# Performance work log

Measured on AMD Instinct MI355X. Metric: run time of the kernel, lower is better.

## Reference

```python
import math
import jax, jax.numpy as jnp
from jax import lax

D_MODEL = 1024
BATCH = 16
SEQ = 256
DEPTH = 4
DEC_BATCH = 2
DEC_SEQ = 1024
PAST_LEN = 256

GRID_W = 64
N_MIXERS = 4
HEAD_DIM = 64
N_HEADS = D_MODEL // HEAD_DIM
N_KV = N_HEADS // 4
GQA_GROUP = N_HEADS // N_KV
DIFF_HEADS = D_MODEL // (2 * HEAD_DIM)
POOL_WINDOWS = (2, 4, 8, 16)
POOL_GROUPS = len(POOL_WINDOWS)
POOL_CH = D_MODEL // POOL_GROUPS
WINDOW = 128
Q_BLOCK = 128
D_FF = ((8 * D_MODEL // 3 + 127) // 128) * 128
CONV_W = 3
ROPE_THETA = 10000.0
EPS = 1e-6
NEG = -1e30
N_POOL = (DEPTH + 3) // 4
N_GQA = (DEPTH + 2) // 4
N_DIFF = (DEPTH + 1) // 4
N_WIN = DEPTH // 4


F32 = jnp.float32


def rmsnorm(x, g):
    xf = x.astype(F32)
    y = xf * lax.rsqrt(jnp.mean(xf * xf, axis=-1, keepdims=True) + EPS)
    return (y * g.astype(F32)).astype(x.dtype)


def modulation(cvec, w_mod, b_mod):
    m = jax.nn.silu(cvec) @ w_mod + b_mod
    return jnp.split(m, 6, axis=-1)


def modulate(h, shift, scale):
    return h * (1 + scale) + shift


def rope_tables(S):
    rows = S // GRID_W
    row = jnp.repeat(jnp.arange(rows), GRID_W).astype(F32)
    col = jnp.tile(jnp.arange(GRID_W), rows).astype(F32)
    half = HEAD_DIM // 2
    inv = ROPE_THETA ** (-jnp.arange(0, half, 2, dtype=F32) / half)
    ang = jnp.stack([row[:, None] * inv, col[:, None] * inv], axis=1)
    return jnp.cos(ang), jnp.sin(ang)


def apply_rope(x, cos, sin):
    shp = x.shape
    xa = x.astype(F32).reshape(shp[:-1] + (2, 2, HEAD_DIM // 4))
    x1, x2 = xa[..., 0, :], xa[..., 1, :]
    bshape = (shp[1],) + (1,) * (x.ndim - 3) + (2, HEAD_DIM // 4)
    cs, sn = cos.reshape(bshape), sin.reshape(bshape)
    out = jnp.stack([x1 * cs - x2 * sn, x2 * cs + x1 * sn], axis=-2)
    return out.reshape(shp).astype(x.dtype)


def pool_mix(h, w_pool, scale):
    B, S, D = h.shape
    hf = h.astype(F32)
    cs = jnp.concatenate([jnp.zeros((B, 1, D), F32), jnp.cumsum(hf, axis=1)], axis=1)
    t = jnp.arange(S)
    outs = []
    for g, w in enumerate(POOL_WINDOWS):
        lo = jnp.clip(t - w // 2, 0, S)
        hi = jnp.clip(t - w // 2 + w, 0, S)
        sl = slice(g * POOL_CH, (g + 1) * POOL_CH)
        csg = cs[:, :, sl]
        cnt = (hi - lo).astype(F32)[None, :, None]
        pooled = (csg[:, hi] - csg[:, lo]) / cnt - hf[:, :, sl]
        outs.append(pooled.astype(h.dtype) @ w_pool[g])
    return jnp.concatenate(outs, axis=-1) * scale


def conv_ffn(h, w_in, conv_w, conv_b, w_out):
    u = h @ w_in
    up = jnp.pad(u, ((0, 0), (1, 1), (0, 0)))
    uc = up[:, :-2] * conv_w[0] + up[:, 1:-1] * conv_w[1] + up[:, 2:] * conv_w[2] + conv_b
    a, b = jnp.split(uc, 2, axis=-1)
    return (jax.nn.silu(a) * b) @ w_out


def gqa_proj(h, w_qkv, qn, kn):
    B, S, _ = h.shape
    qkv = h @ w_qkv
    nq, nk = N_HEADS * HEAD_DIM, N_KV * HEAD_DIM
    q = qkv[..., :nq].reshape(B, S, N_HEADS, HEAD_DIM)
    k = qkv[..., nq:nq + nk].reshape(B, S, N_KV, HEAD_DIM)
    v = qkv[..., nq + nk:].reshape(B, S, N_KV, HEAD_DIM)
    return rmsnorm(q, qn), rmsnorm(k, kn), v


def gqa_attend(q, k, v, sink=None):
    B, S, H, Dh = q.shape
    nb = S // Q_BLOCK
    qb = q.reshape(B, nb, Q_BLOCK, N_KV, GQA_GROUP, Dh).transpose(1, 0, 2, 3, 4, 5)
    scale = Dh ** -0.5

    def one(qblk):
        s = jnp.einsum('bqkgd,blkd->bkgql', qblk, k).astype(F32) * scale
        if sink is not None:
            col = jnp.broadcast_to(sink.astype(F32).reshape(1, N_KV, GQA_GROUP, 1, 1), s.shape[:-1] + (1,))
            p = jax.nn.softmax(jnp.concatenate([s, col], axis=-1), axis=-1)[..., :-1]
        else:
            p = jax.nn.softmax(s, axis=-1)
        return jnp.einsum('bkgql,blkd->bqkgd', p.astype(v.dtype), v)

    o = lax.map(one, qb)
    return o.transpose(1, 0, 2, 3, 4, 5).reshape(B, S, H * Dh)


def window_attend(q, k_lat, v_lat, k_ctx, v_ctx, sink):
    B, S, H, Dh = q.shape
    nb = S // Q_BLOCK
    scale = Dh ** -0.5

    def band(a):
        ap = jnp.pad(a, ((0, 0), (WINDOW, WINDOW), (0, 0), (0, 0)))
        ab = ap.reshape(B, nb + 2, Q_BLOCK, N_KV, Dh)
        return jnp.concatenate([ab[:, :-2], ab[:, 1:-1], ab[:, 2:]], axis=2)

    kw, vw = band(k_lat), band(v_lat)
    qb = q.reshape(B, nb, Q_BLOCK, N_KV, GQA_GROUP, Dh)
    s_loc = jnp.einsum('bnqkgd,bnlkd->bnkgql', qb, kw).astype(F32) * scale
    s_ctx = jnp.einsum('bnqkgd,blkd->bnkgql', qb, k_ctx).astype(F32) * scale
    qi = jnp.arange(Q_BLOCK)[:, None]
    kj = jnp.arange(3 * Q_BLOCK)[None, :]
    kpos = jnp.arange(nb)[:, None, None] * Q_BLOCK - Q_BLOCK + kj
    valid = (jnp.abs(kj - Q_BLOCK - qi) <= WINDOW)[None] & (kpos >= 0) & (kpos < S)
    s_loc = jnp.where(valid[None, :, None, None], s_loc, NEG)
    col = jnp.broadcast_to(sink.astype(F32).reshape(1, 1, N_KV, GQA_GROUP, 1, 1), s_loc.shape[:-1] + (1,))
    p = jax.nn.softmax(jnp.concatenate([s_loc, s_ctx, col], axis=-1), axis=-1)
    nl = 3 * Q_BLOCK
    p_loc = p[..., :nl].astype(v_lat.dtype)
    p_ctx = p[..., nl:-1].astype(v_lat.dtype)
    o = jnp.einsum('bnkgql,bnlkd->bnqkgd', p_loc, vw) + jnp.einsum('bnkgql,blkd->bnqkgd', p_ctx, v_ctx)
    return o.reshape(B, S, H * Dh)


def diff_proj(h, w_qkv, qn, kn):
    B, S, _ = h.shape
    qkv = h @ w_qkv
    q = qkv[..., :D_MODEL].reshape(B, S, DIFF_HEADS, 2, HEAD_DIM)
    k = qkv[..., D_MODEL:2 * D_MODEL].reshape(B, S, DIFF_HEADS, 2, HEAD_DIM)
    v = qkv[..., 2 * D_MODEL:].reshape(B, S, DIFF_HEADS, 2 * HEAD_DIM)
    return rmsnorm(q, qn), rmsnorm(k, kn), v


def diff_attend(q, k, v, lam):
    B, S, H, _, Dh = q.shape
    nb = S // Q_BLOCK
    qb = q.reshape(B, nb, Q_BLOCK, H, 2, Dh).transpose(1, 0, 2, 3, 4, 5)
    scale = Dh ** -0.5

    def one(qblk):
        s = jnp.einsum('bqhcd,blhcd->bhcql', qblk, k).astype(F32) * scale
        p = jax.nn.softmax(s, axis=-1)
        pd = p[:, :, 0] - lam * p[:, :, 1]
        return jnp.einsum('bhql,blhe->bqhe', pd.astype(v.dtype), v)

    o = lax.map(one, qb)
    return o.transpose(1, 0, 2, 3, 4).reshape(B, S, H, 2 * Dh)


def diff_lambda(lq1, lk1, lq2, lk2, lambda_init):
    return (jnp.exp(jnp.sum(lq1.astype(F32) * lk1.astype(F32)))
            - jnp.exp(jnp.sum(lq2.astype(F32) * lk2.astype(F32))) + lambda_init)


def diff_out(o, sub_g, lambda_init, w_o):
    B, S = o.shape[:2]
    o = rmsnorm(o, sub_g) * (1.0 - lambda_init)
    return o.reshape(B, S, D_MODEL) @ w_o


def setup_inputs(seed: int = 0) -> dict:
    key = jax.random.key(seed)
    ks = iter(jax.random.split(key, 64))
    nrm = lambda shape, s=1.0: jax.random.normal(next(ks), shape, F32) * s
    D, F = D_MODEL, D_FF
    return {
        "x_prompt": nrm((BATCH, SEQ, D)),
        "x_sample": nrm((DEC_BATCH, DEC_SEQ, D)),
        "cache_gqa_k": nrm((DEC_BATCH, N_GQA, PAST_LEN, N_KV, HEAD_DIM)),
        "cache_gqa_v": nrm((DEC_BATCH, N_GQA, PAST_LEN, N_KV, HEAD_DIM)),
        "cache_diff_k": nrm((DEC_BATCH, N_DIFF, PAST_LEN, DIFF_HEADS, 2, HEAD_DIM)),
        "cache_diff_v": nrm((DEC_BATCH, N_DIFF, PAST_LEN, DIFF_HEADS, 2 * HEAD_DIM)),
        "cache_win_k": nrm((DEC_BATCH, N_WIN, PAST_LEN, N_KV, HEAD_DIM)),
        "cache_win_v": nrm((DEC_BATCH, N_WIN, PAST_LEN, N_KV, HEAD_DIM)),
        "c": nrm((DEC_BATCH, D)),
        "c_ctx": nrm((D,)),
        "norm1_g": 1.0 + nrm((DEPTH, D), 0.05),
        "norm2_g": 1.0 + nrm((DEPTH, D), 0.05),
        "w_mod": nrm((DEPTH, D, 6 * D), 0.5 * D ** -0.5),
        "b_mod": nrm((DEPTH, 6 * D), 0.02),
        "ffn_w_in": nrm((DEPTH, D, 2 * F), D ** -0.5),
        "ffn_conv_w": nrm((DEPTH, CONV_W, 2 * F), CONV_W ** -0.5),
        "ffn_conv_b": nrm((DEPTH, 2 * F), 0.02),
        "ffn_w_out": nrm((DEPTH, F, D), F ** -0.5),
        "pool_w": nrm((N_POOL, POOL_GROUPS, POOL_CH, POOL_CH), POOL_CH ** -0.5),
        "pool_scale": 1.0 + nrm((N_POOL, D), 0.1),
        "gqa_w_qkv": nrm((N_GQA, D, (N_HEADS + 2 * N_KV) * HEAD_DIM), D ** -0.5),
        "gqa_q_norm": 1.0 + nrm((N_GQA, HEAD_DIM), 0.05),
        "gqa_k_norm": 1.0 + nrm((N_GQA, HEAD_DIM), 0.05),
        "gqa_w_o": nrm((N_GQA, N_HEADS * HEAD_DIM, D), (N_HEADS * HEAD_DIM) ** -0.5),
        "diff_w_qkv": nrm((N_DIFF, D, 3 * D), D ** -0.5),
        "diff_q_norm": 1.0 + nrm((N_DIFF, HEAD_DIM), 0.05),
        "diff_k_norm": 1.0 + nrm((N_DIFF, HEAD_DIM), 0.05),
        "diff_lambda_q1": nrm((N_DIFF, HEAD_DIM), 0.1),
        "diff_lambda_k1": nrm((N_DIFF, HEAD_DIM), 0.1),
        "diff_lambda_q2": nrm((N_DIFF, HEAD_DIM), 0.1),
        "diff_lambda_k2": nrm((N_DIFF, HEAD_DIM), 0.1),
        "diff_sub_norm": 1.0 + nrm((N_DIFF, 2 * HEAD_DIM), 0.05),
        "diff_w_o": nrm((N_DIFF, D, D), D ** -0.5),
        "win_w_qkv": nrm((N_WIN, D, (N_HEADS + 2 * N_KV) * HEAD_DIM), D ** -0.5),
        "win_q_norm": 1.0 + nrm((N_WIN, HEAD_DIM), 0.05),
        "win_k_norm": 1.0 + nrm((N_WIN, HEAD_DIM), 0.05),
        "win_sink": nrm((N_WIN, N_HEADS), 0.5),
        "win_w_o": nrm((N_WIN, N_HEADS * HEAD_DIM, D), (N_HEADS * HEAD_DIM) ** -0.5),
    }


def reference(x_prompt, x_sample, cache_gqa_k, cache_gqa_v, cache_diff_k, cache_diff_v,
              cache_win_k, cache_win_v, c, c_ctx, norm1_g, norm2_g, w_mod, b_mod,
              ffn_w_in, ffn_conv_w, ffn_conv_b, ffn_w_out, pool_w, pool_scale,
              gqa_w_qkv, gqa_q_norm, gqa_k_norm, gqa_w_o,
              diff_w_qkv, diff_q_norm, diff_k_norm, diff_lambda_q1, diff_lambda_k1,
              diff_lambda_q2, diff_lambda_k2, diff_sub_norm, diff_w_o,
              win_w_qkv, win_q_norm, win_k_norm, win_sink, win_w_o):
    xp, xs = x_prompt, x_sample
    cos, sin = rope_tables(xs.shape[1])
# ... rest of the reference not shown
```

## Files before the change

### kernel.hip

```cpp
#ifndef HOST_EMU
#include <hip/hip_runtime.h>
#include <hip/hip_cooperative_groups.h>
#include <cstdio>
#include <cstdint>
#include <cmath>
namespace cg = cooperative_groups;
#endif

#ifndef CFG_BATCH
#define CFG_BATCH 16
#endif
#ifndef FUSE_CONV
#define FUSE_CONV 0
#endif
#ifndef CFG_DFF
#define CFG_DFF 2816
#endif

namespace cfg {
constexpr int D = 1024, BATCH = CFG_BATCH, SEQ = 256, DEC_BATCH = 2, DEC_SEQ = 1024, PAST = 256;
constexpr int TCTX = BATCH * SEQ, TLAT = DEC_BATCH * DEC_SEQ, T = TCTX + TLAT;
constexpr int DFF = CFG_DFF, DFF2 = 2 * DFF;
constexpr int NCOND = 3, MODW = 6 * D;
constexpr float EPS = 1e-6f;
}
using namespace cfg;

typedef unsigned short bf16_t;
#ifdef HOST_EMU
static inline float bf2f(bf16_t v) { unsigned u = (unsigned)v << 16; float f; memcpy(&f, &u, 4); return f; }
static inline bf16_t f2bf(float f) { unsigned u; memcpy(&u, &f, 4); return (bf16_t)((u + 0x7fffu + ((u >> 16) & 1u)) >> 16); }
#else
__device__ __forceinline__ float bf2f(bf16_t v) { return __uint_as_float((unsigned)v << 16); }
__device__ __forceinline__ bf16_t f2bf(float f) { unsigned u = __float_as_uint(f); return (bf16_t)((u + 0x7fffu + ((u >> 16) & 1u)) >> 16); }
#endif

__device__ __forceinline__ int tok_cond(int t) { return t < TCTX ? 0 : 1 + (t - TCTX) / DEC_SEQ; }
__device__ __forceinline__ void tok_seq(int t, int& s0, int& L) {
  if (t < TCTX) { s0 = (t / SEQ) * SEQ; L = SEQ; } else { s0 = TCTX + ((t - TCTX) / DEC_SEQ) * DEC_SEQ; L = DEC_SEQ; }
}
__device__ __forceinline__ float silu_f(float x) { return x / (1.0f + expf(-x)); }

#ifdef HOST_EMU
static inline long opaque_tid() { return (long)blockIdx.x * blockDim.x + threadIdx.x; }
#else
__device__ __forceinline__ long opaque_tid() { int t = (int)(blockIdx.x * blockDim.x + threadIdx.x); asm volatile("" : "+v"(t)); return (long)t; }
#endif
#define GRID_STRIDE(idx, total) \
  for (long idx = opaque_tid(), _gs = (long)gridDim.x * blockDim.x; idx < (long)(total); idx += _gs)

__device__ void nk_copy_x(const float* xp, const float* xs, float* X) {
  GRID_STRIDE(i, (long)T * D) X[i] = i < (long)TCTX * D ? xp[i] : xs[i - (long)TCTX * D];
}

__device__ void nk_mod(const float* c, const float* c_ctx, const float* w_mod, const float* b_mod, float* MOD, int nlayer) {
  GRID_STRIDE(i, (long)nlayer * NCOND * MODW) {
    const int n = (int)(i % MODW), cd = (int)((i / MODW) % NCOND), l = (int)(i / ((long)MODW * NCOND));
    const float* cv = cd == 0 ? c_ctx : c + (cd - 1) * D;
    const float* w = w_mod + (long)l * D * MODW + n;
    float acc = 0.f;
    for (int k = 0; k < D; ++k) acc += silu_f(cv[k]) * w[(long)k * MODW];
    MOD[i] = acc + b_mod[(long)l * MODW + n];
  }
}

__device__ void nk_rope_table(float* ROPE) {
// ... 237 lines not shown
            for (int n = 0; n < 2; ++n) bv[bj][n] = bias ? *(const f32x4*)(bias + bcol0 + bj * HALF + 4 * n) : (f32x4){0.f, 0.f, 0.f, 0.f};
#pragma unroll
        for (int ai = 0; ai < 2; ++ai)
#pragma unroll
            for (int m = 0; m < 4; ++m) { bf16_t* rowp = base + (size_t)(row0 + ai * HALF + m * 16) * ldc + col0;
#pragma unroll
                for (int bj = 0; bj < 2; ++bj) { f32x4 v0 = acc[ai][bj][m][0] + bv[bj][0], v1 = acc[ai][bj][m][1] + bv[bj][1];
                    if (ACT == 1) { f32x2 a = gelu_pk((f32x2){v0[0], v0[1]}), b = gelu_pk((f32x2){v0[2], v0[3]}), c = gelu_pk((f32x2){v1[0], v1[1]}), d = gelu_pk((f32x2){v1[2], v1[3]});
                        v0 = (f32x4){a.x, a.y, b.x, b.y}; v1 = (f32x4){c.x, c.y, d.x, d.y}; }
                    v0 = v0 * sc; v1 = v1 * sc; u32x4 w; w.x = cvt_pk_bf16(v0[0], v0[1]); w.y = cvt_pk_bf16(v0[2], v0[3]); w.z = cvt_pk_bf16(v1[0], v1[1]); w.w = cvt_pk_bf16(v1[2], v1[3]);
                    *(u32x4*)(rowp + bj * HALF) = w; } }
    }
};

struct EpiRes {
    static constexpr bool PERM = false, AFTER_DRAIN = false;
    float* X; const float* Xin_c; const float* Xin_l; const float* MODl; int gate_chunk; const float* colscale; const float* pend; float* slab;
    __device__ __forceinline__ void operator()(const f32x4 (&acc)[2][2][4][2], const Unit& u, int wr, int wc, int fr, int fq) const {
        const int row0 = u.pm * BM + wr * 64 + fr, col0 = u.pn * BM + wc * 32 + 4 * fq;
        const int trow = u.pm * BM; const int cond = trow < TCTX ? 0 : 1 + (trow - TCTX) / DEC_SEQ;
        const float* gate = MODl + (size_t)cond * MODW + gate_chunk * D;
        f32x4 gv[2][2];
#pragma unroll
        for (int bj = 0; bj < 2; ++bj)
#pragma unroll
            for (int n = 0; n < 2; ++n) { gv[bj][n] = *(const f32x4*)(gate + col0 + bj * HALF + n * 16); if (colscale) gv[bj][n] = gv[bj][n] * *(const f32x4*)(colscale + col0 + bj * HALF + n * 16); }
        if (u.kh == 0) {
#pragma unroll
          for (int ai = 0; ai < 2; ++ai)
#pragma unroll
            for (int m = 0; m < 4; ++m) { const size_t off = (size_t)(row0 + ai * HALF + m * 16) * D + col0;
#pragma unroll
                for (int bj = 0; bj < 2; ++bj)
#pragma unroll
                    for (int n = 0; n < 2; ++n) { f32x4* p = (f32x4*)(X + off + bj * HALF + n * 16); f32x4 v = *(const f32x4*)((trow < TCTX ? Xin_c : Xin_l) + off + bj * HALF + n * 16) + gv[bj][n] * acc[ai][bj][m][n];
                        if (pend) v = v + *(const f32x4*)(pend + off + bj * HALF + n * 16);
                        *p = v; }
                asm volatile("" ::: "memory"); }
        } else {
#pragma unroll
          for (int ai = 0; ai < 2; ++ai)
#pragma unroll
            for (int m = 0; m < 4; ++m) { const size_t off = (size_t)(row0 + ai * HALF + m * 16) * D + col0;
#pragma unroll
                for (int bj = 0; bj < 2; ++bj)
#pragma unroll
                    for (int n = 0; n < 2; ++n) *(f32x4*)(slab + off + bj * HALF + n * 16) = gv[bj][n] * acc[ai][bj][m][n]; }
        }
    }
};

struct EpiConv {
    static constexpr bool PERM = true, AFTER_DRAIN = false;
    bf16_t* G; const float* cw; const float* cb; float* edgebuf; bf16_t* scr;
    __device__ __forceinline__ static void unpack8(const u32x4 r, float (&x)[8]) { x[0] = __uint_as_float(r.x << 16); x[1] = __uint_as_float(r.x & 0xffff0000u); x[2] = __uint_as_float(r.y << 16); x[3] = __uint_as_float(r.y & 0xffff0000u);
        x[4] = __uint_as_float(r.z << 16); x[5] = __uint_as_float(r.z & 0xffff0000u); x[6] = __uint_as_float(r.w << 16); x[7] = __uint_as_float(r.w & 0xffff0000u); }
    __device__ __forceinline__ void operator()(const f32x4 (&acc)[2][2][4][2], const Unit& u, int wr, int wc, int fr, int fq) const {
#pragma unroll
        for (int ai = 0; ai < 2; ++ai)
#pragma unroll
            for (int m = 0; m < 4; ++m) { bf16_t* rowp = scr + (size_t)(ai * HALF + wr * 64 + m * 16 + fr) * 256 + wc * 32 + 8 * fq;
#pragma unroll
                for (int bj = 0; bj < 2; ++bj) { const f32x4 v0 = acc[ai][bj][m][0], v1 = acc[ai][bj][m][1];
                    u32x4 w; w.x = cvt_pk_bf16(v0[0], v0[1]); w.y = cvt_pk_bf16(v0[2], v0[3]); w.z = cvt_pk_bf16(v1[0], v1[1]); w.w = cvt_pk_bf16(v1[2], v1[3]);
                    *(u32x4*)(rowp + bj * HALF) = w; } }
        __syncthreads();
        int tid = threadIdx.x; asm volatile("" : "+v"(tid));
        const int cg = tid & 15, rc = tid >> 4, r0 = rc * 8;
        u32x4 raw[2][10];
#pragma unroll
        for (int hf = 0; hf < 2; ++hf) { const bf16_t* base = scr + (size_t)r0 * 256 + hf * HALF + 8 * cg;
            raw[hf][0] = *(const u32x4*)(rc > 0 ? base - 256 : base);
#pragma unroll
            for (int k = 0; k < 8; ++k) raw[hf][k + 1] = *(const u32x4*)(base + k * 256);
            raw[hf][9] = *(const u32x4*)(rc < 31 ? base + 8 * 256 : base); }
        const int gcol = u.pn * 128 + 8 * cg;
        float w0[2][8], w1[2][8], w2[2][8], bb[2][8];
#pragma unroll
        for (int hf = 0; hf < 2; ++hf) { const int col = hf * DFF + gcol;
#pragma unroll
            for (int e = 0; e < 8; e += 4) { const f32x4 a0 = *(const f32x4*)(cw + col + e), a1 = *(const f32x4*)(cw + DFF2 + col + e), a2 = *(const f32x4*)(cw + 2 * DFF2 + col + e), a3 = *(const f32x4*)(cb + col + e);
#pragma unroll
                for (int q = 0; q < 4; ++q) { w0[hf][e + q] = a0[q]; w1[hf][e + q] = a1[q]; w2[hf][e + q] = a2[q]; bb[hf][e + q] = a3[q]; } } }
        if (rc == 0) { raw[0][0] = (u32x4){0u, 0u, 0u, 0u}; raw[1][0] = (u32x4){0u, 0u, 0u, 0u}; }
        if (rc == 31) { raw[0][9] = (u32x4){0u, 0u, 0u, 0u}; raw[1][9] = (u32x4){0u, 0u, 0u, 0u}; }
        if (u.pm * BM >= TCTX && (rc == 0 || rc == 31)) {
            float* eb = edgebuf + ((size_t)((u.pm - TCTX / BM) * (DFF / 128) + u.pn) * 4 + (rc == 0 ? 0 : 2)) * 256 + 8 * cg;
#pragma unroll
            for (int hf = 0; hf < 2; ++hf)
#pragma unroll
                for (int k = 0; k < 2; ++k) { float x[8]; unpack8(rc == 0 ? raw[hf][1 + k] : raw[hf][7 + k], x);
                    *(f32x4*)(eb + k * 256 + hf * 128) = (f32x4){x[0], x[1], x[2], x[3]}; *(f32x4*)(eb + k * 256 + hf * 128 + 4) = (f32x4){x[4], x[5], x[6], x[7]}; } }
        float up[2][8], uc[2][8], un[2][8];
        unpack8(raw[0][0], up[0]); unpack8(raw[1][0], up[1]); unpack8(raw[0][1], uc[0]); unpack8(raw[1][1], uc[1]);
        bf16_t* gp = G + (size_t)(u.pm * BM + r0) * DFF + gcol;
#pragma unroll
        for (int r = 0; r < 8; ++r) {
            unpack8(raw[0][r + 2], un[0]); unpack8(raw[1][r + 2], un[1]);
            u32x4 o; unsigned ow[4];
#pragma unroll
            for (int e = 0; e < 8; e += 2) { float y[2];
#pragma unroll
                for (int q = 0; q < 2; ++q) { const float a = uc[0][e + q] * w1[0][e + q] + bb[0][e + q] + up[0][e + q] * w0[0][e + q] + un[0][e + q] * w2[0][e + q];
                    const float b = uc[1][e + q] * w1[1][e + q] + bb[1][e + q] + up[1][e + q] * w0[1][e + q] + un[1][e + q] * w2[1][e + q];
                    y[q] = a / (1.0f + __expf(-a)) * b; }
                ow[e >> 1] = cvt_pk_bf16(y[0], y[1]); }
            o.x = ow[0]; o.y = ow[1]; o.z = ow[2]; o.w = ow[3];
            *(u32x4*)(gp + (size_t)r * DFF) = o;
#pragma unroll
            for (int hf = 0; hf < 2; ++hf)
#pragma unroll
                for (int e = 0; e < 8; ++e) { up[hf][e] = uc[hf][e]; uc[hf][e] = un[hf][e]; }
        }
    }
};

template <class Epi, class Sched, bool ALIGN_EPI = false, bool SP2 = false>
__device__ __forceinline__ void gemm_phase(PG8_LAS unsigned char* lds, const Gemm g, const Sched& S, const Epi& E) {
    int tid_ = threadIdx.x; asm volatile("" : "+v"(tid_));
    const int tid = tid_, wid = __builtin_amdgcn_readfirstlane(tid >> 6), lane = tid & 63, wr = wid >> 2, wc = wid & 3, fr = lane & 15, fq = lane >> 4;
    const int K = g.K / g.ksplit, nt = K / BK;
    unsigned voffA[2], voffB[2];
#pragma unroll
    for (int i = 0; i < 2; ++i) { int R, C; stage_rc(tid * 16 + i * 8192, R, C); const int Rb = Epi::PERM ? ((R & ~31) + perm32(R & 31)) : R;
        voffA[i] = (unsigned)(R * g.lda + C) * 2u; voffB[i] = (unsigned)(Rb * g.ldb + C) * 2u; }
    const size_t kstep = (size_t)(BK * 2);
    const size_t hstepA = (size_t)HALF * g.lda * 2, hstepB = (size_t)HALF * g.ldb * 2;
    const size_t tstepA = 2 * hstepA, tstepB = 2 * hstepB, pnstepA = (size_t)g.a_pn_step * 2, khstep = (size_t)K * 2;
    const unsigned ldsw = (unsigned)wid * 1024u;
    const int aoff = lds_byte(wr * 64 + fr, fq * 8), boff = lds_byte(wc * 32 + fr, fq * 8);
#define PG8_SA(b, h) (((b) * 2 + (h)) * HTB)
#define PG8_SB(b, h) ((4 + (b) * 2 + (h)) * HTB)
#define PG8_STAGE(bufoff, gbase, voff) do { _Pragma("unroll") for (int _i = 0; _i < 2; ++_i) \
        __builtin_amdgcn_global_load_lds((const unsigned*)((const char*)(gbase) + (voff)[_i]), (PG8_LAS unsigned*)(lds + (bufoff) + ldsw + _i * 8192), 16, 0, 0); } while (0)
#define PG8_LDA(dst, b, h) do { _Pragma("unroll") for (int m = 0; m < 4; ++m) _Pragma("unroll") for (int k = 0; k < 2; ++k) dst[m][k] = *(const PG8_LAS bf16x8*)(lds + PG8_SA(b, h) + aoff + m * 2048 + k * 1024); } while (0)
#define PG8_LDB(dst, b, h) do { _Pragma("unroll") for (int n = 0; n < 2; ++n) _Pragma("unroll") for (int k = 0; k < 2; ++k) dst[n][k] = *(const PG8_LAS bf16x8*)(lds + PG8_SB(b, h) + boff + n * 2048 + k * 1024); } while (0)
#define PG8_MMA(ai, bj, At, Bt) do { __builtin_amdgcn_s_setprio(1); _Pragma("unroll") for (int m = 0; m < 4; ++m) _Pragma("unroll") for (int n = 0; n < 2; ++n) _Pragma("unroll") for (int k = 0; k < 2; ++k) \
        acc[ai][bj][m][n] = __builtin_amdgcn_mfma_f32_16x16x32_bf16(Bt[n][k], At[m][k], acc[ai][bj][m][n], 0, 0, 0); __builtin_amdgcn_s_setprio(0); } while (0)
#define PG8_WAIT_V(n) asm volatile("s_waitcnt vmcnt(" #n ")" ::: "memory")
#define PG8_WAIT_L(n) asm volatile("s_waitcnt lgkmcnt(" #n ")" ::: "memory")
#define PG8_BAR __builtin_amdgcn_s_barrier()
#define PG8_SCHED __builtin_amdgcn_sched_barrier(0)
    Unit cur, nxt; int ui = 0;
    if (!S.next(0, cur)) return;
    f32x4 acc[2][2][4][2];
#pragma unroll
    for (int a = 0; a < 2; ++a)
#pragma unroll
        for (int b = 0; b < 2; ++b)
#pragma unroll
            for (int m = 0; m < 4; ++m)
#pragma unroll
                for (int n = 0; n < 2; ++n) acc[a][b][m][n] = (f32x4){0.f, 0.f, 0.f, 0.f};
    bf16x8 At[4][2], B0[2][2], B1[2][2];
    const char* cA = (const char*)g.A + (size_t)cur.pm * tstepA + (size_t)cur.pn * pnstepA + (size_t)cur.kh * khstep; const char* cB = (const char*)g.Bt + (size_t)cur.pn * tstepB + (size_t)cur.kh * khstep;
    S.a_ready(cur);
    if constexpr (SP2) {
        PG8_STAGE(PG8_SB(0, 0), cB, voffB); PG8_STAGE(PG8_SB(0, 1), cB + hstepB, voffB); PG8_STAGE(PG8_SA(0, 0), cA, voffA); PG8_STAGE(PG8_SA(0, 1), cA + hstepA, voffA);
        if (wr == 1) PG8_BAR;
        PG8_WAIT_V(2); PG8_BAR;
        PG8_STAGE(PG8_SB(1, 0), cB + kstep, voffB); PG8_STAGE(PG8_SA(1, 0), cA + kstep, voffA); PG8_STAGE(PG8_SB(1, 1), cB + hstepB + kstep, voffB);
        PG8_WAIT_V(6); PG8_BAR;
    } else {
        PG8_STAGE(PG8_SB(0, 0), cB, voffB); PG8_STAGE(PG8_SA(0, 0), cA, voffA); PG8_STAGE(PG8_SB(0, 1), cB + hstepB, voffB); PG8_STAGE(PG8_SA(0, 1), cA + hstepA, voffA);
        if (wr == 1) PG8_BAR;
// ... 318 lines not shown
    u32x4 raw[2][RC + 2];
#pragma unroll
    for (int hf = 0; hf < 2; ++hf) {
      const bf16_t* base = U + (size_t)r0 * DFF2 + hf * DFF + 8 * cg;
      raw[hf][0] = *(const u32x4*)(has_prev ? base - DFF2 : base);
#pragma unroll
      for (int k = 0; k < RC; ++k) raw[hf][k + 1] = *(const u32x4*)(base + (size_t)k * DFF2);
      raw[hf][RC + 1] = *(const u32x4*)(has_next ? base + (size_t)RC * DFF2 : base);
    }
    float w0[2][8], w1[2][8], w2[2][8], bb[2][8];
#pragma unroll
    for (int hf = 0; hf < 2; ++hf) { const int col = hf * DFF + 8 * cg;
#pragma unroll
      for (int e = 0; e < 8; e += 4) { const f32x4 a0 = *(const f32x4*)(cw + col + e), a1 = *(const f32x4*)(cw + DFF2 + col + e), a2 = *(const f32x4*)(cw + 2 * DFF2 + col + e), a3 = *(const f32x4*)(cb + col + e);
#pragma unroll
        for (int q = 0; q < 4; ++q) { w0[hf][e + q] = a0[q]; w1[hf][e + q] = a1[q]; w2[hf][e + q] = a2[q]; bb[hf][e + q] = a3[q]; } } }
    if (!has_prev) { raw[0][0] = (u32x4){0u, 0u, 0u, 0u}; raw[1][0] = (u32x4){0u, 0u, 0u, 0u}; }
    if (!has_next) { raw[0][RC + 1] = (u32x4){0u, 0u, 0u, 0u}; raw[1][RC + 1] = (u32x4){0u, 0u, 0u, 0u}; }
    float up[2][8], uc[2][8], un[2][8];
    unpack8(raw[0][0], up[0]); unpack8(raw[1][0], up[1]); unpack8(raw[0][1], uc[0]); unpack8(raw[1][1], uc[1]);
#pragma unroll
    for (int r = 0; r < RC; ++r) {
      unpack8(raw[0][r + 2], un[0]); unpack8(raw[1][r + 2], un[1]);
      float y[8];
#pragma unroll
      for (int e = 0; e < 8; ++e) {
        const float a = uc[0][e] * w1[0][e] + bb[0][e] + up[0][e] * w0[0][e] + un[0][e] * w2[0][e];
        const float b = uc[1][e] * w1[1][e] + bb[1][e] + up[1][e] * w0[1][e] + un[1][e] * w2[1][e];
        y[e] = a / (1.0f + __expf(-a)) * b;
      }
      *(u32x4*)(G + (size_t)(r0 + r) * DFF + 8 * cg) = pack8(y);
#pragma unroll
      for (int hf = 0; hf < 2; ++hf)
#pragma unroll
        for (int e = 0; e < 8; ++e) { up[hf][e] = uc[hf][e]; uc[hf][e] = un[hf][e]; }
    }
  }
}


__device__ __forceinline__ void ph_conv_fixup(const float* edgebuf, const float* cw, const float* cb, bf16_t* G) {
  const int tid0 = (opaque_block() * 512 + opaque_i((int)threadIdx.x)), nth = (int)(gridDim.x * blockDim.x);
  for (int i = tid0; i < 6 * DFF; i += nth) {
    const int sm = i / DFF, f = i - sm * DFF, tu = (sm / 3) * 4 + (sm % 3), pn = f >> 7, cc = f & 127;
    const float* eu = edgebuf + ((size_t)(tu * (DFF / 128) + pn) * 4) * 256 + cc; const float* el = edgebuf + ((size_t)((tu + 1) * (DFF / 128) + pn) * 4) * 256 + cc;
    float o[2][2];
#pragma unroll
    for (int bj = 0; bj < 2; ++bj) { const int col = bj * DFF + f; const float w0 = cw[col], w1 = cw[DFF2 + col], w2 = cw[2 * DFF2 + col], bb = cb[col];
      const float u254 = eu[2 * 256 + bj * 128], u255 = eu[3 * 256 + bj * 128], l0 = el[0 * 256 + bj * 128], l1 = el[1 * 256 + bj * 128];
      o[0][bj] = u255 * w1 + bb + u254 * w0 + l0 * w2; o[1][bj] = l0 * w1 + bb + u255 * w0 + l1 * w2; }
    const int rowU = TCTX + (tu + 1) * 256 - 1;
    G[(size_t)rowU * DFF + f] = (bf16_t)(pk_bf16(o[0][0] / (1.0f + __expf(-o[0][0])) * o[0][1], 0.f) & 0xffffu);
    G[(size_t)(rowU + 1) * DFF + f] = (bf16_t)(pk_bf16(o[1][0] / (1.0f + __expf(-o[1][0])) * o[1][1], 0.f) & 0xffffu);
  }
}

__device__ __forceinline__ void transpose_item(const float* W, int K, int N, bf16_t* WT, LAS float* scr, int item, int lane, bool pair_ab = false) {
  const int nblk = N / 32, kb = item / nblk, nb = item % nblk, k0 = 64 * kb, n0 = 32 * nb;
  int r0 = n0; if (pair_ab) { const int half = n0 >= DFF ? 1 : 0, np = n0 - half * DFF; r0 = 256 * (np / 128) + 128 * half + np % 128; }
#pragma unroll 8
  for (int i = 0; i < 32; ++i) { const int kk = 2 * i + (lane >> 5); scr[kk * 33 + (lane & 31)] = W[(size_t)(k0 + kk) * N + n0 + (lane & 31)]; }
  asm volatile("s_waitcnt lgkmcnt(0)" ::: "memory");
  const int c = lane & 7;
#pragma unroll
  for (int j = 0; j < 4; ++j) { const int n = (lane >> 3) + 8 * j; const LAS float* sp = scr + (8 * c) * 33 + n;
    u32x4 o; o.x = pk_bf16(sp[0 * 33], sp[1 * 33]); o.y = pk_bf16(sp[2 * 33], sp[3 * 33]); o.z = pk_bf16(sp[4 * 33], sp[5 * 33]); o.w = pk_bf16(sp[6 * 33], sp[7 * 33]);
    *(u32x4*)(WT + (size_t)(r0 + n) * K + k0 + 8 * c) = o; }
  asm volatile("s_waitcnt lgkmcnt(0)" ::: "memory");
}

__device__ __forceinline__ void ph_prologue(const Params& P, const Ctx& c, LAS unsigned char* lds) {
  const WaveId w = wave_id(); const int tid = opaque_i((int)threadIdx.x);
  {
    LAS float* S = (LAS float*)lds;
    LAS float* red = (LAS float*)(lds + 12288);
    for (int i = tid; i < 3 * D; i += 512) { const int cd = i / D, k = i - cd * D; const float v = cd == 0 ? pin(P, I_CCTX)[k] : pin(P, I_C)[(cd - 1) * D + k]; S[i] = v / (1.0f + expf(-v)); }
    __syncthreads();
    for (int item = opaque_block(); item < 4 * 48; item += (int)gridDim.x) {
      const int l = item / 48, n0 = (item % 48) * 128, h = w.lane >> 5, n4 = w.lane & 31;
      const float* W = pin(P, I_WMOD) + (size_t)l * D * MODW + n0 + 4 * n4;
      f32x4 acc[3] = {{0.f, 0.f, 0.f, 0.f}, {0.f, 0.f, 0.f, 0.f}, {0.f, 0.f, 0.f, 0.f}};
#pragma unroll 8
      for (int i = 0; i < 64; ++i) { const int k = 128 * w.wave + 2 * i + h; const f32x4 wv = *(const f32x4*)(W + (size_t)k * MODW);
        acc[0] += S[k] * wv; acc[1] += S[D + k] * wv; acc[2] += S[2 * D + k] * wv; }
#pragma unroll
      for (int cd = 0; cd < 3; ++cd) { acc[cd].x += shx(acc[cd].x, 32, w.lane); acc[cd].y += shx(acc[cd].y, 32, w.lane); acc[cd].z += shx(acc[cd].z, 32, w.lane); acc[cd].w += shx(acc[cd].w, 32, w.lane); }
      if (h == 0) {
#pragma unroll
        for (int cd = 0; cd < 3; ++cd) *(LAS f32x4*)(red + (w.wave * 3 + cd) * 128 + 4 * n4) = acc[cd]; }
      __syncthreads();
      if (tid < 384) { const int cd = tid >> 7, nn = tid & 127; float sum = pin(P, I_BMOD)[(size_t)l * MODW + n0 + nn];
#pragma unroll
        for (int ww = 0; ww < 8; ++ww) sum += red[(ww * 3 + cd) * 128 + nn];
        c.MOD()[((size_t)l * NCOND + cd) * MODW + n0 + nn] = sum; }
      __syncthreads();
    }
  }
  for (int i = opaque_block() * 512 + tid; i < DEC_SEQ * 32; i += (int)gridDim.x * 512) {
    const int pos = i / 32, a = (i / 16) % 2, f = i % 16;
    const float inv = powf(10000.0f, -(float)(2 * f) / 32.0f), ang = (a == 0 ? (float)(pos / 64) : (float)(pos % 64)) * inv;
    c.ROPE()[2 * i] = cosf(ang); c.ROPE()[2 * i + 1] = sinf(ang);
  }
  __syncthreads();
  {
    LAS float* scr = (LAS float*)(lds + w.wave * 16384);
    constexpr int I_IN = (D / 64) * (DFF2 / 32), I_OUT = (DFF / 64) * (D / 32), I_Q15 = (D / 64) * (1536 / 32), I_Q30 = (D / 64) * (3072 / 32), I_O = (D / 64) * (D / 32), I_P = (256 / 64) * (256 / 32);
// ... 279 lines not shown
  { unsigned* b0_ = (unsigned*)(P.ws + WS_CTL); asm volatile("" : "+s"(b0_)); (void)xcd_barrier_post(b0_, MISC + 8); }
#define BAR_NOW() do { XcdBarrier bar_; { unsigned* b0_ = (unsigned*)(P.ws + WS_CTL); asm volatile("" : "+s"(b0_)); bar_.bar = b0_; } bar_.x = xb_xcc_id(); bar_.st = (volatile LAS unsigned*)((LAS unsigned char*)lds_raw + 131072 + 320) + 8; xcd_barrier(bar_); } while (0)
#define GSYNC() do { if (USE_CG_SYNC) grid.sync(); else BAR_NOW(); if (REP_SYNC) { if (USE_CG_SYNC) grid.sync(); else BAR_NOW(); } } while (0)
#define NAIVE(step) do { naive_step((step), P, c); } while (0)
#define GEMM_RUN(step, rep_) do { GemmDesc g; gemm_desc((step), P, c, g); \
    pg8::Gemm gg{g.A, g.Bt, T, g.N, g.K, g.lda, g.ldb, g.a_pn_step, g.ksplit}; pg8::StaticOrder S; S.init(T, g.N, (int)gridDim.x, opaque_block(), g.ksplit); \
    if (g.res) { float* slab_ = (float*)(c.ws_p() + (pend == (const float*)(c.ws_p() + WS_SA) ? WS_SB : WS_SA)); \
      float* xw_ = (rep_) == 0 ? c.X() : (float*)(g.K == DFF ? c.Ub() : c.Gb()); const bool first_ = ((step) == N_PRE + 7); \
      pg8::EpiRes E{xw_, first_ ? pin(P, I_XP) : (const float*)xw_, first_ ? pin(P, I_XS) - (size_t)TCTX * D : (const float*)xw_, MODl, g.gate_chunk, g.colscale, pend, slab_}; pg8::gemm_phase<pg8::EpiRes, pg8::StaticOrder, true, true>(lds, gg, S, E); \
      if ((rep_) == 0) pend = g.ksplit > 1 ? (const float*)slab_ : nullptr; } \
    else { pg8::EpiBf16<0> E{g.C, g.ldc, nullptr, 0, 0, 1.f}; pg8::gemm_phase<pg8::EpiBf16<0>, pg8::StaticOrder, true, true>(lds, gg, S, E); } } while (0)
#define GEMM_STEP(step) do { GEMM_RUN(step, 0); if (REP_GEMM) { __syncthreads(); GEMM_RUN(step, 1); } } while (0)
  const float* pend = nullptr;
  if (FAST_PRO) { for (int rep_ = 0; rep_ < 1 + REP_PRO; ++rep_) ph_prologue(P, c, (LAS unsigned char*)lds_raw); GSYNC(); }
  else { NAIVE(0); GSYNC(); NAIVE(1); GSYNC(); NAIVE(2); GSYNC(); }
#pragma unroll 1
  for (int l = 0; l < 4; ++l) {
    const int s0 = N_PRE + l * STEPS_PER_LAYER;
    const float* MODl = c.MOD() + (size_t)l * NCOND * MODW;
    if (FAST_NORM) { for (int rep_ = 0; rep_ < 1 + REP_ELEM; ++rep_) ph_norm(l == 0 ? pin(P, I_XP) : (const float*)c.X(), l == 0 ? pin(P, I_XS) - (size_t)TCTX * D : (const float*)c.X(), pend, pin(P, I_N1G) + l * D, MODl, 0, 1, c.Hb()); GSYNC(); }
    else { NAIVE(s0 + 0); GSYNC(); NAIVE(s0 + 1); GSYNC(); }
    if (l == 0) {
      if (FAST_POOL) { for (int rep_ = 0; rep_ < 1 + REP_ELEM; ++rep_) ph_pool(c.Hb(), c.PDb()); } else NAIVE(s0 + 2);
      GSYNC();
    } else {
      GEMM_STEP(s0 + 2); GSYNC();
      if (FAST_QKPOST) {
        if (l == 2) ph_qkpost(c.QKVb(), 3072, 16, 16, 16, 1024, 2048, pin(P, I_DQN), pin(P, I_DKN), c.ROPE(), c.o_dk(), c.o_dv());
        else ph_qkpost(c.QKVb(), 1536, 16, 4, 4, 1024, 1280, pin(P, l == 1 ? I_GQN : I_WQN), pin(P, l == 1 ? I_GKN : I_WKN), c.ROPE(), l == 1 ? c.o_gk() : c.o_wk(), l == 1 ? c.o_gv() : c.o_wv());
      } else NAIVE(s0 + 3);
      GSYNC();
      if (FAST_ATTN) {
        const float lam_init = 0.8f - 0.6f * expf(-0.3f * (float)l);
        for (int rep_ = 0; rep_ < 1 + REP_ATTN; ++rep_) {
        if (l == 2) { const att::Args A{c.QKVb(), 3072, 1024, 2048, pin(P, I_CDK), pin(P, I_CDV), 1024, nullptr, pin(P, I_DLQ1), pin(P, I_DLK1), pin(P, I_DLQ2), pin(P, I_DLK2), lam_init, pin(P, I_DSUB), c.Ob()};
          att::phase<2>(A, (LAS unsigned char*)lds_raw); }
        else if (l == 1) { const att::Args A{c.QKVb(), 1536, 1024, 1280, pin(P, I_CGK), pin(P, I_CGV), 256, nullptr, nullptr, nullptr, nullptr, nullptr, 0.f, nullptr, c.Ob()};
          att::phase<0>(A, (LAS unsigned char*)lds_raw); }
        else { const att::Args A{c.QKVb(), 1536, 1024, 1280, pin(P, I_CWK), pin(P, I_CWV), 256, pin(P, I_WSINK), nullptr, nullptr, nullptr, nullptr, 0.f, nullptr, c.Ob()};
          att::phase<1>(A, (LAS unsigned char*)lds_raw); }
        }
        GSYNC();
      } else {
        NAIVE(s0 + 5); GSYNC();
        if (l == 2) { NAIVE(s0 + 6); GSYNC(); }
      }
    }
    GEMM_STEP(s0 + 7); GSYNC();
    if (FAST_NORM) { for (int rep_ = 0; rep_ < 1 + REP_ELEM; ++rep_) ph_norm(c.X(), c.X(), pend, pin(P, I_N2G) + l * D, MODl, 3, 4, c.Hb()); GSYNC(); }
    else { NAIVE(s0 + 8); GSYNC(); NAIVE(s0 + 9); GSYNC(); }
    if (FUSE_CONV) {
      GemmDesc g; gemm_desc(s0 + 10, P, c, g);
      pg8::Gemm gg{g.A, g.Bt, T, g.N, g.K, g.lda, g.ldb, g.a_pn_step, 1}; pg8::StaticOrder S; S.init(T, g.N, (int)gridDim.x, opaque_block(), 1);
      pg8::EpiConv E{c.Gb(), pin(P, I_FCW) + (size_t)l * 3 * DFF2, pin(P, I_FCB) + (size_t)l * DFF2, (float*)(c.ws_p() + WS_EDGE), c.Ub() + (size_t)opaque_block() * 65536};
      pg8::gemm_phase<pg8::EpiConv, pg8::StaticOrder, true, true>(lds, gg, S, E);
      GSYNC();
      ph_conv_fixup((const float*)(c.ws_p() + WS_EDGE), pin(P, I_FCW) + (size_t)l * 3 * DFF2, pin(P, I_FCB) + (size_t)l * DFF2, c.Gb());
    } else {
    GEMM_STEP(s0 + 10); GSYNC();
    if (FAST_CONV) { for (int rep_ = 0; rep_ < 1 + REP_ELEM; ++rep_) ph_convgate(c.Ub(), pin(P, I_FCW) + (size_t)l * 3 * DFF2, pin(P, I_FCB) + (size_t)l * DFF2, c.Gb()); } else NAIVE(s0 + 11);
    }
    GSYNC();
    GEMM_STEP(s0 + 12);
    if (l < 3) GSYNC();
  }
  if (pend) {
    GSYNC();
    const WaveId w = wave_id();
    for (int t = w.gw; t < T; t += w.ngw) { f32x4* xr = (f32x4*)(c.X() + (size_t)t * D) + w.lane; const f32x4* pr = (const f32x4*)(pend + (size_t)t * D) + w.lane;
#pragma unroll
      for (int j = 0; j < 4; ++j) xr[64 * j] = xr[64 * j] + pr[64 * j]; }
  }
}
#endif

extern "C" void kernel_launch(void* const* d_in, const int* in_sizes, int n_in, void* d_out, int out_size, void* d_ws, size_t ws_size,
                              hipStream_t stream) {
  (void)in_sizes; (void)n_in; (void)out_size;
  Params P{};
  for (int i = 0; i < N_IN; ++i) P.in[i] = (const float*)d_in[i];
  P.out = (float*)d_out; P.ws = (unsigned char*)d_ws;
#ifdef HOST_EMU
  for (int step = 0; step < N_STEPS; ++step) { if (step_is_noop(step)) continue; emu_launch(256, 8, [&] { const Ctx c = make_ctx(P); naive_step(step, P, c); }); }
#else
  static int grid_blocks = 0;
  if (!grid_blocks) {
    if (ws_size < WS_END) { fprintf(stderr, "kernel_launch: workspace too small (%zu < %zu)\n", ws_size, (size_t)WS_END); grid_blocks = -1; return; }
    int dev = 0, cus = 0, per_cu = 0;
    (void)hipGetDevice(&dev);
    (void)hipDeviceGetAttribute(&cus, hipDeviceAttributeMultiprocessorCount, dev);
    (void)hipFuncSetAttribute((const void*)mega, hipFuncAttributeMaxDynamicSharedMemorySize, LDS_BYTES);
    (void)hipOccupancyMaxActiveBlocksPerMultiprocessor(&per_cu, mega, 512, LDS_BYTES);
    if (per_cu < 1) { fprintf(stderr, "kernel_launch: occupancy query says %d blocks per CU\n", per_cu); per_cu = 1; }
    if (per_cu > 1) per_cu = 1;
    grid_blocks = cus * per_cu;
  }
  if (grid_blocks < 0) return;
  if (hipMemsetAsync((char*)d_ws + WS_CTL, 0, CTL_ZERO_BYTES, stream) != hipSuccess) { fprintf(stderr, "kernel_launch: hipMemsetAsync of the control words failed\n"); return; }
  void* args[] = {&P};
  hipError_t e = hipLaunchCooperativeKernel((void*)mega, dim3(grid_blocks), dim3(512), args, LDS_BYTES, stream);
  if (e != hipSuccess) fprintf(stderr, "cooperative launch failed: %s (grid %d)\n", hipGetErrorString(e), grid_blocks);
#endif
}
```

Baseline: 1.477 ms.

## Enable fused conv-gate GEMM epilogue with register shuffles and per-unit edge fixup

Turns on the fused path where the FFN input GEMM's epilogue applies the 3-tap depthwise conv and SiLU gate directly. The epilogue now exchanges neighbouring rows with ds_bpermute and a small LDS edge buffer instead of staging the whole tile through a global scratch slab. The grid-wide sync and separate fixup pass are replaced by a per-unit fixup run just before the output GEMM, following the same unit schedule. This removes a full memory round trip of the intermediate and one grid barrier. The cost is more register pressure in the epilogue and reliance on that unit ordering for correctness.

```diff
diff --git a/kernel.hip b/kernel.hip
--- a/kernel.hip
+++ b/kernel.hip
@@ -11,7 +11,7 @@
 #define CFG_BATCH 16
 #endif
 #ifndef FUSE_CONV
-#define FUSE_CONV 0
+#define FUSE_CONV 1
 #endif
 #ifndef CFG_DFF
 #define CFG_DFF 2816
@@ -355,65 +355,76 @@
 
 struct EpiConv {
     static constexpr bool PERM = true, AFTER_DRAIN = false;
-    bf16_t* G; const float* cw; const float* cb; float* edgebuf; bf16_t* scr;
-    __device__ __forceinline__ static void unpack8(const u32x4 r, float (&x)[8]) { x[0] = __uint_as_float(r.x << 16); x[1] = __uint_as_float(r.x & 0xffff0000u); x[2] = __uint_as_float(r.y << 16); x[3] = __uint_as_float(r.y & 0xffff0000u);
-        x[4] = __uint_as_float(r.z << 16); x[5] = __uint_as_float(r.z & 0xffff0000u); x[6] = __uint_as_float(r.w << 16); x[7] = __uint_as_float(r.w & 0xffff0000u); }
-    __device__ __forceinline__ void operator()(const f32x4 (&acc)[2][2][4][2], const Unit& u, int wr, int wc, int fr, int fq) const {
+    bf16_t* G; const float* cw; const float* cb; float* edgebuf; PG8_LAS unsigned* E;
+    __device__ __forceinline__ static unsigned perm(unsigned v, int src4) { return (unsigned)__builtin_amdgcn_ds_bpermute(src4, (int)v); }
+    __device__ __forceinline__ static float lo(unsigned u) { return __uint_as_float(u << 16); }
+    __device__ __forceinline__ static float hi(unsigned u) { return __uint_as_float(u & 0xffff0000u); }
+    __device__ __forceinline__ void operator()(const f32x4 (&acc)[2][2][4][2], const Unit& u, int wr, int wc, int fr_in, int fq_in) const {
+        int fr = fr_in, fq = fq_in; asm volatile("" : "+v"(fr), "+v"(fq));
+        const int lane = fq * 16 + fr, srcP4 = ((lane & 48) | ((fr + 15) & 15)) << 2, srcN4 = ((lane & 48) | ((fr + 1) & 15)) << 2;
+        const int lc = wc * 32 + 8 * fq;
+        unsigned pk[2][2][4][4];
 #pragma unroll
         for (int ai = 0; ai < 2; ++ai)
 #pragma unroll
-            for (int m = 0; m < 4; ++m) { bf16_t* rowp = scr + (size_t)(ai * HALF + wr * 64 + m * 16 + fr) * 256 + wc * 32 + 8 * fq;
-#pragma unroll
-                for (int bj = 0; bj < 2; ++bj) { const f32x4 v0 = acc[ai][bj][m][0], v1 = acc[ai][bj][m][1];
-                    u32x4 w; w.x = cvt_pk_bf16(v0[0], v0[1]); w.y = cvt_pk_bf16(v0[2], v0[3]); w.z = cvt_pk_bf16(v1[0], v1[1]); w.w = cvt_pk_bf16(v1[2], v1[3]);
-                    *(u32x4*)(rowp + bj * HALF) = w; } }
-        __syncthreads();
-        int tid = threadIdx.x; asm volatile("" : "+v"(tid));
-        const int cg = tid & 15, rc = tid >> 4, r0 = rc * 8;
-        u32x4 raw[2][10];
-#pragma unroll
-        for (int hf = 0; hf < 2; ++hf) { const bf16_t* base = scr + (size_t)r0 * 256 + hf * HALF + 8 * cg;
-            raw[hf][0] = *(const u32x4*)(rc > 0 ? base - 256 : base);
-#pragma unroll
-            for (int k = 0; k < 8; ++k) raw[hf][k + 1] = *(const u32x4*)(base + k * 256);
-            raw[hf][9] = *(const u32x4*)(rc < 31 ? base + 8 * 256 : base); }
-        const int gcol = u.pn * 128 + 8 * cg;
-        float w0[2][8], w1[2][8], w2[2][8], bb[2][8];
-#pragma unroll
-        for (int hf = 0; hf < 2; ++hf) { const int col = hf * DFF + gcol;
+          for (int bj = 0; bj < 2; ++bj)
+#pragma unroll
+            for (int m = 0; m < 4; ++m)
+#pragma unroll
+              for (int n = 0; n < 2; ++n) { const f32x4 v = acc[ai][bj][m][n]; pk[ai][bj][m][2 * n] = cvt_pk_bf16(v[0], v[1]); pk[ai][bj][m][2 * n + 1] = cvt_pk_bf16(v[2], v[3]); }
+        if (fr == 0 || fr == 15) { const int which = fr == 0 ? 0 : 1;
+#pragma unroll
+          for (int ai = 0; ai < 2; ++ai)
+#pragma unroll
+            for (int bj = 0; bj < 2; ++bj) { u32x4 w;
+              if (fr == 0) { w.x = pk[ai][bj][0][0]; w.y = pk[ai][bj][0][1]; w.z = pk[ai][bj][0][2]; w.w = pk[ai][bj][0][3]; } else { w.x = pk[ai][bj][3][0]; w.y = pk[ai][bj][3][1]; w.z = pk[ai][bj][3][2]; w.w = pk[ai][bj][3][3]; }
+              *(PG8_LAS u32x4*)(E + (((ai * 2 + wr) * 2 + which) * 2 + bj) * 64 + (lc >> 1)) = w; } }
+        if (u.pm * BM >= TCTX) { const bool top = (wr == 0 && fr < 2), bot = (wr == 1 && fr >= 14);
+          if (top || bot) { const int r4 = top ? fr : fr - 12; float* eb = edgebuf + ((size_t)((u.pm - TCTX / BM) * (DFF / 128) + u.pn) * 4 + r4) * 256 + lc;
+#pragma unroll
+            for (int bj = 0; bj < 2; ++bj) { unsigned q0, q1, q2, q3;
+              if (top) { q0 = pk[0][bj][0][0]; q1 = pk[0][bj][0][1]; q2 = pk[0][bj][0][2]; q3 = pk[0][bj][0][3]; } else { q0 = pk[1][bj][3][0]; q1 = pk[1][bj][3][1]; q2 = pk[1][bj][3][2]; q3 = pk[1][bj][3][3]; }
+              *(f32x4*)(eb + bj * 128) = (f32x4){lo(q0), hi(q0), lo(q1), hi(q1)}; *(f32x4*)(eb + bj * 128 + 4) = (f32x4){lo(q2), hi(q2), lo(q3), hi(q3)}; } } }
+        asm volatile("s_waitcnt lgkmcnt(0)" ::: "memory"); __builtin_amdgcn_s_barrier(); asm volatile("" ::: "memory");
+        const int gcol = u.pn * 128 + lc;
+#pragma unroll
+        for (int ai = 0; ai < 2; ++ai) {
+          float ca[4][8];
+#pragma unroll
+          for (int bj = 0; bj < 2; ++bj) {
+            const int col = bj * DFF + gcol;
+            float w0[8], w1[8], w2[8], bb[8];
 #pragma unroll
             for (int e = 0; e < 8; e += 4) { const f32x4 a0 = *(const f32x4*)(cw + col + e), a1 = *(const f32x4*)(cw + DFF2 + col + e), a2 = *(const f32x4*)(cw + 2 * DFF2 + col + e), a3 = *(const f32x4*)(cb + col + e);
 #pragma unroll
-                for (int q = 0; q < 4; ++q) { w0[hf][e + q] = a0[q]; w1[hf][e + q] = a1[q]; w2[hf][e + q] = a2[q]; bb[hf][e + q] = a3[q]; } } }
-        if (rc == 0) { raw[0][0] = (u32x4){0u, 0u, 0u, 0u}; raw[1][0] = (u32x4){0u, 0u, 0u, 0u}; }
-        if (rc == 31) { raw[0][9] = (u32x4){0u, 0u, 0u, 0u}; raw[1][9] = (u32x4){0u, 0u, 0u, 0u}; }
-        if (u.pm * BM >= TCTX && (rc == 0 || rc == 31)) {
-            float* eb = edgebuf + ((size_t)((u.pm - TCTX / BM) * (DFF / 128) + u.pn) * 4 + (rc == 0 ? 0 : 2)) * 256 + 8 * cg;
-#pragma unroll
-            for (int hf = 0; hf < 2; ++hf)
-#pragma unroll
-                for (int k = 0; k < 2; ++k) { float x[8]; unpack8(rc == 0 ? raw[hf][1 + k] : raw[hf][7 + k], x);
-                    *(f32x4*)(eb + k * 256 + hf * 128) = (f32x4){x[0], x[1], x[2], x[3]}; *(f32x4*)(eb + k * 256 + hf * 128 + 4) = (f32x4){x[4], x[5], x[6], x[7]}; } }
-        float up[2][8], uc[2][8], un[2][8];
-        unpack8(raw[0][0], up[0]); unpack8(raw[1][0], up[1]); unpack8(raw[0][1], uc[0]); unpack8(raw[1][1], uc[1]);
-        bf16_t* gp = G + (size_t)(u.pm * BM + r0) * DFF + gcol;
-#pragma unroll
-        for (int r = 0; r < 8; ++r) {
-            unpack8(raw[0][r + 2], un[0]); unpack8(raw[1][r + 2], un[1]);
-            u32x4 o; unsigned ow[4];
-#pragma unroll
-            for (int e = 0; e < 8; e += 2) { float y[2];
-#pragma unroll
-                for (int q = 0; q < 2; ++q) { const float a = uc[0][e + q] * w1[0][e + q] + bb[0][e + q] + up[0][e + q] * w0[0][e + q] + un[0][e + q] * w2[0][e + q];
-                    const float b = uc[1][e + q] * w1[1][e + q] + bb[1][e + q] + up[1][e + q] * w0[1][e + q] + un[1][e + q] * w2[1][e + q];
-                    y[q] = a / (1.0f + __expf(-a)) * b; }
-                ow[e >> 1] = cvt_pk_bf16(y[0], y[1]); }
-            o.x = ow[0]; o.y = ow[1]; o.z = ow[2]; o.w = ow[3];
-            *(u32x4*)(gp + (size_t)r * DFF) = o;
-#pragma unroll
-            for (int hf = 0; hf < 2; ++hf)
-#pragma unroll
-                for (int e = 0; e < 8; ++e) { up[hf][e] = uc[hf][e]; uc[hf][e] = un[hf][e]; }
+              for (int q = 0; q < 4; ++q) { w0[e + q] = a0[q]; w1[e + q] = a1[q]; w2[e + q] = a2[q]; bb[e + q] = a3[q]; } }
+            u32x4 eP = (u32x4){0u, 0u, 0u, 0u}, eN = (u32x4){0u, 0u, 0u, 0u};
+            if (wr == 1) eP = *(const PG8_LAS u32x4*)(E + (((ai * 2 + 0) * 2 + 1) * 2 + bj) * 64 + (lc >> 1));
+            else if (ai == 1) eP = *(const PG8_LAS u32x4*)(E + (((0 * 2 + 1) * 2 + 1) * 2 + bj) * 64 + (lc >> 1));
+            if (wr == 0) eN = *(const PG8_LAS u32x4*)(E + (((ai * 2 + 1) * 2 + 0) * 2 + bj) * 64 + (lc >> 1));
+            else if (ai == 0) eN = *(const PG8_LAS u32x4*)(E + (((1 * 2 + 0) * 2 + 0) * 2 + bj) * 64 + (lc >> 1));
+            unsigned spm1[4] = {eP.x, eP.y, eP.z, eP.w}, sn0[4];
+#pragma unroll
+            for (int h = 0; h < 4; ++h) sn0[h] = perm(pk[ai][bj][0][h], srcN4);
+#pragma unroll
+            for (int m = 0; m < 4; ++m) {
+              unsigned sp[4], sn1[4] = {eN.x, eN.y, eN.z, eN.w};
+#pragma unroll
+              for (int h = 0; h < 4; ++h) { sp[h] = perm(pk[ai][bj][m][h], srcP4); if (m < 3) sn1[h] = perm(pk[ai][bj][m < 3 ? m + 1 : 3][h], srcN4); }
+#pragma unroll
+              for (int h = 0; h < 4; ++h) {
+                const unsigned pv = fr == 0 ? spm1[h] : sp[h], nx = fr == 15 ? sn1[h] : sn0[h], cu = pk[ai][bj][m][h];
+                const float c0 = lo(cu) * w1[2 * h] + bb[2 * h] + lo(pv) * w0[2 * h] + lo(nx) * w2[2 * h];
+                const float c1 = hi(cu) * w1[2 * h + 1] + bb[2 * h + 1] + hi(pv) * w0[2 * h + 1] + hi(nx) * w2[2 * h + 1];
+                if (bj == 0) { ca[m][2 * h] = c0; ca[m][2 * h + 1] = c1; }
+                else { ca[m][2 * h] = ca[m][2 * h] / (1.0f + __expf(-ca[m][2 * h])) * c0; ca[m][2 * h + 1] = ca[m][2 * h + 1] / (1.0f + __expf(-ca[m][2 * h + 1])) * c1; }
+                spm1[h] = sp[h]; sn0[h] = sn1[h];
+              }
+              if (bj == 1) { u32x4 w; w.x = cvt_pk_bf16(ca[m][0], ca[m][1]); w.y = cvt_pk_bf16(ca[m][2], ca[m][3]); w.z = cvt_pk_bf16(ca[m][4], ca[m][5]); w.w = cvt_pk_bf16(ca[m][6], ca[m][7]);
+                *(u32x4*)(G + (size_t)(u.pm * BM + ai * HALF + wr * 64 + m * 16 + fr) * DFF + gcol) = w; }
+            }
+            asm volatile("" ::: "memory");
+          }
         }
     }
 };
@@ -838,6 +849,27 @@
     const int rowU = TCTX + (tu + 1) * 256 - 1;
     G[(size_t)rowU * DFF + f] = (bf16_t)(pk_bf16(o[0][0] / (1.0f + __expf(-o[0][0])) * o[0][1], 0.f) & 0xffffu);
     G[(size_t)(rowU + 1) * DFF + f] = (bf16_t)(pk_bf16(o[1][0] / (1.0f + __expf(-o[1][0])) * o[1][1], 0.f) & 0xffffu);
+  }
+}
+
+__device__ __forceinline__ void conv_fixup_unit(const float* edgebuf, const float* cw, const float* cb, bf16_t* G, int pm, int f0, int nf) {
+  if (pm * 256 < TCTX) return;
+  const int tl = pm - TCTX / 256, tid = opaque_i((int)threadIdx.x);
+  const bool up = (tl & 3) != 0, dn = (tl & 3) != 3;
+  for (int i = tid; i < nf; i += 512) {
+    const int f = f0 + i, pn = f >> 7, cc = f & 127;
+    const float* eo = edgebuf + ((size_t)(tl * (DFF / 128) + pn) * 4) * 256 + cc;
+    float ga[2], gb[2];
+#pragma unroll
+    for (int bj = 0; bj < 2; ++bj) { const int col = bj * DFF + f; const float w0 = cw[col], w1 = cw[DFF2 + col], w2 = cw[2 * DFF2 + col], bb = cb[col];
+      const float o0 = eo[0 * 256 + bj * 128], o1 = eo[1 * 256 + bj * 128], o254 = eo[2 * 256 + bj * 128], o255 = eo[3 * 256 + bj * 128];
+      float pu = 0.f, nd = 0.f;
+      if (up) pu = (eo - (size_t)(DFF / 128) * 4 * 256)[3 * 256 + bj * 128];
+      if (dn) nd = (eo + (size_t)(DFF / 128) * 4 * 256)[0 * 256 + bj * 128];
+      const float c0 = o0 * w1 + bb + pu * w0 + o1 * w2, c255 = o255 * w1 + bb + o254 * w0 + nd * w2;
+      if (bj == 0) { ga[0] = c0; ga[1] = c255; } else { gb[0] = c0; gb[1] = c255; } }
+    if (up) G[(size_t)(pm * 256) * DFF + f] = (bf16_t)(pk_bf16(ga[0] / (1.0f + __expf(-ga[0])) * gb[0], 0.f) & 0xffffu);
+    if (dn) G[(size_t)(pm * 256 + 255) * DFF + f] = (bf16_t)(pk_bf16(ga[1] / (1.0f + __expf(-ga[1])) * gb[1], 0.f) & 0xffffu);
   }
 }
 
@@ -1223,15 +1255,18 @@
     if (FUSE_CONV) {
       GemmDesc g; gemm_desc(s0 + 10, P, c, g);
       pg8::Gemm gg{g.A, g.Bt, T, g.N, g.K, g.lda, g.ldb, g.a_pn_step, 1}; pg8::StaticOrder S; S.init(T, g.N, (int)gridDim.x, opaque_block(), 1);
-      pg8::EpiConv E{c.Gb(), pin(P, I_FCW) + (size_t)l * 3 * DFF2, pin(P, I_FCB) + (size_t)l * DFF2, (float*)(c.ws_p() + WS_EDGE), c.Ub() + (size_t)opaque_block() * 65536};
+      pg8::EpiConv E{c.Gb(), pin(P, I_FCW) + (size_t)l * 3 * DFF2, pin(P, I_FCB) + (size_t)l * DFF2, (float*)(c.ws_p() + WS_EDGE), (PG8_LAS unsigned*)(lds + 131072 + 1024)};
       pg8::gemm_phase<pg8::EpiConv, pg8::StaticOrder, true, true>(lds, gg, S, E);
-      GSYNC();
-      ph_conv_fixup((const float*)(c.ws_p() + WS_EDGE), pin(P, I_FCW) + (size_t)l * 3 * DFF2, pin(P, I_FCB) + (size_t)l * DFF2, c.Gb());
     } else {
     GEMM_STEP(s0 + 10); GSYNC();
     if (FAST_CONV) { for (int rep_ = 0; rep_ < 1 + REP_ELEM; ++rep_) ph_convgate(c.Ub(), pin(P, I_FCW) + (size_t)l * 3 * DFF2, pin(P, I_FCB) + (size_t)l * DFF2, c.Gb()); } else NAIVE(s0 + 11);
     }
     GSYNC();
+    if (FUSE_CONV) {
+      GemmDesc g; gemm_desc(s0 + 12, P, c, g); pg8::StaticOrder S; S.init(T, g.N, (int)gridDim.x, opaque_block(), g.ksplit); pg8::Unit u;
+      for (int i = 0; S.next(i, u); ++i) conv_fixup_unit((const float*)(c.ws_p() + WS_EDGE), pin(P, I_FCW) + (size_t)l * 3 * DFF2, pin(P, I_FCB) + (size_t)l * DFF2, c.Gb(), u.pm, u.kh * (DFF / g.ksplit), DFF / g.ksplit);
+      asm volatile("s_waitcnt vmcnt(0)" ::: "memory"); __syncthreads();
+    }
     GEMM_STEP(s0 + 12);
     if (l < 3) GSYNC();
   }
```

Result: faster. 1.404 ms (-4.9%).
